# Kernel optimization log

Hardware: AMD Instinct MI355X
Metric: run time of the kernel (lower is better)

Reference implementation:

```python
"""One inference step of a hybrid flow-matching backbone (Hymba-style parallel head groups:
bidirectional RWKV-7 time mixing + chunked gMLP spatial gating, SwiGLU channel mixer, adaLN
modulation, context as an un-noised prefix sharing the trunk weights).

Inputs:
  x_prompt    (BATCH, SEQ, D_MODEL)          context tokens of new requests (group i)
  x_sample    (DEC_BATCH, DEC_SEQ, D_MODEL)  noisy latent tokens on a GRID_W-wide grid (group ii)
  state_rwkv  (DEC_BATCH, DEPTH, 2, N_HEADS_A, HEAD_A, HEAD_A) cached final context-scan states
              of group (ii) (axis 2: 0 = forward scan, 1 = backward scan; matrix S[v, k])
  c           (DEC_BATCH, D_MODEL)           conditioning vector of the latent requests
  c_ctx       (D_MODEL,)                     learned conditioning vector for context tokens
  + per-layer weights stacked on a leading DEPTH axis.
Outputs (tuple):
  y_prompt        (BATCH, SEQ, D_MODEL)          context stream after the last layer + final RMSNorm
  y_sample        (DEC_BATCH, DEC_SEQ, D_MODEL)  latent stream after the last layer + final RMSNorm
  new_state_rwkv  (BATCH, DEPTH, 2, N_HEADS_A, HEAD_A, HEAD_A) final context-scan states per layer
"""
import jax, jax.numpy as jnp
from jax import lax

D_MODEL = 2048
BATCH = 16
SEQ = 256
DEPTH = 4
DEC_BATCH = 4
DEC_SEQ = 4096

GRID_W = 64
D_MIX = D_MODEL
D_A = D_MIX // 2
HEAD_A = 64
N_HEADS_A = D_A // HEAD_A
D_B = D_MIX - D_A
N_GROUPS_B = 8
HEAD_B = D_B // N_GROUPS_B
CHUNK = 128
DECAY_LORA = 64
A_LORA = 64
GATE_LORA = 160
C_SHIFT = 3 * D_A + DECAY_LORA + A_LORA + GATE_LORA
P_IN = C_SHIFT + 2 * D_B
D_FF = -(-8 * D_MODEL // (3 * 256)) * 256
RMS_EPS = 1e-6
GN_EPS = HEAD_A * 1e-5
LN_EPS = 1e-5
F32 = jnp.float32


def _rmsnorm(x, g):
    xf = x.astype(F32)
    y = xf * lax.rsqrt(jnp.mean(xf * xf, axis=-1, keepdims=True) + RMS_EPS)
    return (y * g).astype(x.dtype)


def _shift_context(p, mu):
    prev = jnp.pad(p[:, :-1], ((0, 0), (1, 0), (0, 0)))
    nxt = jnp.pad(p[:, 1:], ((0, 0), (0, 1), (0, 0)))
    return p + mu[0] * (prev - p) + mu[1] * (nxt - p)


def _shift_grid(p, mu):
    B, T, C = p.shape
    rows = T // GRID_W
    g = p.reshape(B, rows, GRID_W, C)
    left = jnp.pad(g[:, :, :-1], ((0, 0), (0, 0), (1, 0), (0, 0)))
    right = jnp.pad(g[:, :, 1:], ((0, 0), (0, 0), (0, 1), (0, 0)))
    up = jnp.pad(g[:, :-1], ((0, 0), (1, 0), (0, 0), (0, 0)))
    down = jnp.pad(g[:, 1:], ((0, 0), (0, 1), (0, 0), (0, 0)))
    out = g + mu[0] * (left - g) + mu[1] * (right - g) + mu[2] * (up - g) + mu[3] * (down - g)
    return out.reshape(B, T, C)


def _delta_scan(r, w, k, v, aa, bb, s0, reverse):
    xs = tuple(jnp.moveaxis(t, 1, 0) for t in (r, w, k, v, aa, bb))

    def step(S, inp):
        r_t, w_t, k_t, v_t, a_t, b_t = inp
        sa = jnp.einsum('bhvk,bhk->bhv', S, a_t)
        S = S * w_t[:, :, None, :] + sa[..., None] * b_t[:, :, None, :] + v_t[..., None] * k_t[:, :, None, :]
        return S, jnp.einsum('bhvk,bhk->bhv', S, r_t)

    s_fin, ys = lax.scan(step, s0, xs, reverse=reverse)
    return jnp.moveaxis(ys, 0, 1), s_fin


def _group_norm(y, w, b):
    mean = jnp.mean(y, axis=-1, keepdims=True)
    yc = y - mean
    var = jnp.mean(yc * yc, axis=-1, keepdims=True)
    return yc * lax.rsqrt(var + GN_EPS) * w + b


def _rwkv7_bidir(p, s0, lp):
    dtype = p.dtype
    p = p.astype(F32)
    B, T, _ = p.shape
    r, k, v, wd, ad, gd = jnp.split(
        p, [D_A, 2 * D_A, 3 * D_A, 3 * D_A + DECAY_LORA, 3 * D_A + DECAY_LORA + A_LORA], axis=-1)
    heads = lambda t: t.reshape(B, T, N_HEADS_A, HEAD_A)
    kk = heads(k * lp['k_k'])
    kk = kk * lax.rsqrt(jnp.maximum(jnp.sum(kk * kk, axis=-1, keepdims=True), 1e-24))
    gate = jax.nn.sigmoid(gd) @ lp['g2']
    rh, vh = heads(r), heads(v)
    wt = jnp.tanh(wd)
    out = jnp.zeros((B, T, N_HEADS_A, HEAD_A), F32)
    finals = []
    for d in range(2):
        w_log = -jax.nn.softplus(-(lp['w0'][d] + wt @ lp['w2'][d])) - 0.5
        decay = heads(jnp.exp(-jnp.exp(w_log)))
        a = jax.nn.sigmoid(lp['a0'][d] + ad @ lp['a2'][d])
        kd = heads(k * (1.0 + (a - 1.0) * lp['k_a']))
        y, s_fin = _delta_scan(rh, decay, kd, vh, -kk, kk * heads(a),
                               s0[:, d].astype(F32), reverse=(d == 1))
        out = out + _group_norm(y, lp['gn_w'], lp['gn_b']) \
            + jnp.sum(rh * kd * lp['r_k'], axis=-1, keepdims=True) * vh
        finals.append(s_fin)
    o = (out.reshape(B, T, D_A) * gate).astype(dtype)
    return o, jnp.stack(finals, axis=1)


def _chunk_gmlp(p, lp):
    dtype = p.dtype
    B, T, _ = p.shape
    u, v = jnp.split(p, 2, axis=-1)
    v = v.astype(F32).reshape(B, T // CHUNK, CHUNK, N_GROUPS_B, HEAD_B)
    mean = jnp.mean(v, axis=-1, keepdims=True)
    vc = v - mean
    v = vc * lax.rsqrt(jnp.mean(vc * vc, axis=-1, keepdims=True) + LN_EPS) * lp['gmlp_ln_g'] + lp['gmlp_ln_b']
    s = jnp.einsum('gij,bnjgd->bnigd', lp['w_spatial'], v) + lp['b_spatial'].T[:, :, None]
    return (u * s.reshape(B, T, D_B)).astype(dtype)


def _layer(x, mod, s0, shift_fn, lp):
    sh1, sc1, g1, sh2, sc2, g2 = jnp.split(mod, 6, axis=-1)
    h = _rmsnorm(x, lp['norm1_g']) * (1.0 + sc1) + sh1
    p = h @ lp['w_in']
    o_a, s_fin = _rwkv7_bidir(shift_fn(p[..., :C_SHIFT], lp['mu_shift']), s0, lp)
    o_b = _chunk_gmlp(jax.nn.gelu(p[..., C_SHIFT:]), lp)
    x = x + g1 * (jnp.concatenate([o_a, o_b], axis=-1) @ lp['w_out'])
    h = _rmsnorm(x, lp['norm2_g']) * (1.0 + sc2) + sh2
    ff = (jax.nn.silu(h @ lp['w_ffn_gate']) * (h @ lp['w_ffn_up'])) @ lp['w_ffn_down']
    return x + g2 * ff, s_fin


def setup_inputs(seed: int = 0) -> dict:
    key = jax.random.key(seed)
    ks = jax.random.split(key, 32)
    nrm = lambda k, shape, s: jax.random.normal(k, shape, F32) * s
    L = DEPTH
    return {
        'x_prompt': nrm(ks[0], (BATCH, SEQ, D_MODEL), 1.0),
        'x_sample': nrm(ks[1], (DEC_BATCH, DEC_SEQ, D_MODEL), 1.0),
        'state_rwkv': nrm(ks[2], (DEC_BATCH, DEPTH, 2, N_HEADS_A, HEAD_A, HEAD_A), 1.0),
        'c': nrm(ks[3], (DEC_BATCH, D_MODEL), 1.0),
        'c_ctx': nrm(ks[4], (D_MODEL,), 1.0),
        'w_mod': nrm(ks[5], (L, D_MODEL, 6 * D_MODEL), 0.5 * D_MODEL ** -0.5),
        'b_mod': nrm(ks[6], (L, 6 * D_MODEL), 0.02),
        'norm1_g': 1.0 + nrm(ks[7], (L, D_MODEL), 0.05),
        'w_in': nrm(ks[8], (L, D_MODEL, P_IN), D_MODEL ** -0.5),
        'mu_shift': jax.random.uniform(ks[9], (L, 4, C_SHIFT), F32, 0.0, 0.5),
        'w0': jax.random.uniform(ks[10], (L, 2, D_A), F32, -4.0, 1.0),
        'w2': nrm(ks[11], (L, 2, DECAY_LORA, D_A), 0.5 * DECAY_LORA ** -0.5),
        'a0': nrm(ks[12], (L, 2, D_A), 0.5),
        'a2': nrm(ks[13], (L, 2, A_LORA, D_A), 0.5 * A_LORA ** -0.5),
        'g2': nrm(ks[14], (L, GATE_LORA, D_A), GATE_LORA ** -0.5),
        'k_k': 0.85 + nrm(ks[15], (L, D_A), 0.05),
        'k_a': 1.0 + nrm(ks[16], (L, D_A), 0.05),
        'r_k': nrm(ks[17], (L, N_HEADS_A, HEAD_A), 0.1),
        'gn_w': 1.0 + nrm(ks[18], (L, N_HEADS_A, HEAD_A), 0.05),
        'gn_b': nrm(ks[19], (L, N_HEADS_A, HEAD_A), 0.02),
        'gmlp_ln_g': 1.0 + nrm(ks[20], (L, N_GROUPS_B, HEAD_B), 0.05),
        'gmlp_ln_b': nrm(ks[21], (L, N_GROUPS_B, HEAD_B), 0.02),
        'w_spatial': nrm(ks[22], (L, N_GROUPS_B, CHUNK, CHUNK), CHUNK ** -0.5),
        'b_spatial': 1.0 + nrm(ks[23], (L, N_GROUPS_B, CHUNK), 0.05),
        'w_out': nrm(ks[24], (L, D_MIX, D_MODEL), D_MIX ** -0.5),
        'norm2_g': 1.0 + nrm(ks[25], (L, D_MODEL), 0.05),
        'w_ffn_gate': nrm(ks[26], (L, D_MODEL, D_FF), D_MODEL ** -0.5),
        'w_ffn_up': nrm(ks[27], (L, D_MODEL, D_FF), D_MODEL ** -0.5),
        'w_ffn_down': nrm(ks[28], (L, D_FF, D_MODEL), D_FF ** -0.5),
        'final_norm_g': 1.0 + nrm(ks[29], (D_MODEL,), 0.05),
    }


def reference(x_prompt, x_sample, state_rwkv, c, c_ctx, w_mod, b_mod, norm1_g, w_in, mu_shift,
              w0, w2, a0, a2, g2, k_k, k_a, r_k, gn_w, gn_b, gmlp_ln_g, gmlp_ln_b, w_spatial,
              b_spatial, w_out, norm2_g, w_ffn_gate, w_ffn_up, w_ffn_down, final_norm_g):
    x_ctx = x_prompt
    x_lat = x_sample
    s0_ctx = jnp.zeros((x_prompt.shape[0], 2, N_HEADS_A, HEAD_A, HEAD_A), F32)
    ctx_states = []
    for l in range(DEPTH):
        lp = {
            'norm1_g': norm1_g[l], 'w_in': w_in[l], 'mu_shift': mu_shift[l],
            'w0': w0[l], 'w2': w2[l], 'a0': a0[l], 'a2': a2[l], 'g2': g2[l],
            'k_k': k_k[l], 'k_a': k_a[l], 'r_k': r_k[l], 'gn_w': gn_w[l], 'gn_b': gn_b[l],
            'gmlp_ln_g': gmlp_ln_g[l], 'gmlp_ln_b': gmlp_ln_b[l],
            'w_spatial': w_spatial[l], 'b_spatial': b_spatial[l], 'w_out': w_out[l],
            'norm2_g': norm2_g[l], 'w_ffn_gate': w_ffn_gate[l], 'w_ffn_up': w_ffn_up[l],
            'w_ffn_down': w_ffn_down[l],
        }
        mod_ctx = (jax.nn.silu(c_ctx) @ w_mod[l] + b_mod[l])[None, None, :]
        mod_lat = (jax.nn.silu(c) @ w_mod[l] + b_mod[l])[:, None, :]
        x_ctx, s_ctx = _layer(x_ctx, mod_ctx, s0_ctx, _shift_context, lp)
        ctx_states.append(s_ctx)
        x_lat, _ = _layer(x_lat, mod_lat, state_rwkv[:, l], _shift_grid, lp)
    new_state_rwkv = jnp.stack(ctx_states, axis=1).astype(x_prompt.dtype)
    y_prompt = _rmsnorm(x_ctx, final_norm_g)
    y_sample = _rmsnorm(x_lat, final_norm_g)
    return (y_prompt, y_sample, new_state_rwkv)
```

## Files before the change

### kernel.hip

```cpp
#include <hip/hip_runtime.h>
#include <cstdio>
#include <cstdint>

#ifndef PROBE_DUP
#define PROBE_DUP -1
#endif
#ifndef PROBE_SUB
#define PROBE_SUB 0
#endif
#ifndef MK_N_LAUNCHES
#define MK_N_LAUNCHES 1
#endif

namespace pg8 {
#define PG8_LAS __attribute__((address_space(3)))
typedef unsigned short bf16_t;
typedef short bf16x8 __attribute__((ext_vector_type(8)));
typedef float f32x4 __attribute__((ext_vector_type(4)));
typedef unsigned u32x4 __attribute__((ext_vector_type(4)));
constexpr int BM = 256, BK = 64, HALF = 128, HTB = HALF * BK * 2  , STAGE_BYTES = 8 * HTB, NXCD = 8, WGM = 8;

__host__ __device__ __forceinline__ int lds_byte(int r, int c) { const int st = (r >> 4) * 2 + (c >> 5), rr = r & 15, cc = c & 31, ob = rr * 64 + cc * 2; return st * 1024 + (ob ^ (((ob >> 9) & 1) << 5)); }
__host__ __device__ __forceinline__ void stage_rc(int b, int& R, int& C) { const int st = b / 1024, sb = b % 1024, swz = sb ^ (((sb >> 9) & 1) << 5); R = (st >> 1) * 16 + swz / 64; C = (st & 1) * 32 + (swz % 64) / 2; }
__host__ __device__ __forceinline__ int perm32(int rho) { const int n = rho >> 4, i = rho & 15; return 8 * (i >> 2) + 4 * n + (i & 3); }
// ... 161 lines not shown
constexpr int PIN = CSH + 2 * DB;
constexpr int PINP = 5632;
constexpr int DFF = 5632, NGU = 2 * DFF;
constexpr int MODW = 6 * D;
constexpr float RMS_EPS = 1e-6f, GN_EPS = 64.0f * 1e-5f, LN_EPS = 1e-5f;

constexpr size_t MiB = 1u << 20;
constexpr size_t WS_CTL = 0, CTL_ZERO_BYTES = 1 * MiB;
constexpr size_t WS_MOD = 1 * MiB;
constexpr size_t WS_W2T = 2 * MiB;
constexpr size_t WS_A2T = 3 * MiB;
constexpr size_t WS_G2T = 4 * MiB;
constexpr size_t WS_WSP = 6 * MiB;
constexpr size_t WS_BONUS = 7 * MiB;
constexpr size_t SZ_WIN = (size_t)PINP * D * 2, SZ_WOUT = (size_t)D * D * 2, SZ_WGU = (size_t)NGU * D * 2, SZ_WD = (size_t)D * DFF * 2;
constexpr size_t WS_WIN = 16 * MiB;
constexpr size_t WS_WOUT = WS_WIN + NL * SZ_WIN;
constexpr size_t WS_WGU = WS_WOUT + NL * SZ_WOUT;
constexpr size_t WS_WD = WS_WGU + NL * SZ_WGU;
constexpr size_t WS_H = WS_WD + NL * SZ_WD;
constexpr size_t WS_O = WS_H + (size_t)M * D * 2;
constexpr size_t WS_P = WS_O + (size_t)M * D * 2;
constexpr size_t WS_PS = WS_P + (size_t)M * PINP * 2;
constexpr size_t SZ_T16 = (size_t)M * DA * 2;
constexpr size_t WS_GATE = WS_PS + (size_t)M * CSH * 2;
constexpr size_t SZ_CH = (size_t)(M / 64) * NH * 2 * 8192;
constexpr size_t WS_PST = WS_GATE + SZ_T16;
constexpr size_t WS_NCT = WS_PST + SZ_CH;
constexpr size_t WS_PYT = WS_NCT + SZ_CH;
constexpr size_t WS_QYT = WS_PYT + SZ_CH;
constexpr size_t WS_VTG = WS_QYT + SZ_CH;
constexpr size_t WS_SC = WS_VTG + SZ_CH;
constexpr size_t WS_LORA = WS_SC + SZ_CH;
constexpr size_t WS_END1 = WS_LORA + (size_t)M * 288 * 2;
constexpr size_t WS_HID = WS_GATE;
constexpr size_t WS_END = WS_END1 > WS_HID + (size_t)M * DFF * 2 ? WS_END1 : WS_HID + (size_t)M * DFF * 2;
constexpr int CW_BAR = 4096;
constexpr int CW_SPLIT = 16384;
static_assert((CW_SPLIT + NL * 640 * 64) * 4 <= (int)CTL_ZERO_BYTES, "control words inside the memset region");

constexpr int RING_BYTES = 131072;
constexpr int LDSCTL_OFF = 15 * 9216, MISC_OFF = LDSCTL_OFF + 320;
constexpr int LDS_BYTES = 147456;

#define GAS __attribute__((address_space(1)))
#define LAS __attribute__((address_space(3)))
typedef unsigned short bf16;
typedef float f32x4 __attribute__((ext_vector_type(4)));
typedef float f32x2 __attribute__((ext_vector_type(2)));
typedef short bf16x8 __attribute__((ext_vector_type(8)));
typedef unsigned u32x4 __attribute__((ext_vector_type(4)));
typedef unsigned u32x2 __attribute__((ext_vector_type(2)));
#define LDS_WAIT() asm volatile("s_waitcnt lgkmcnt(0)" ::: "memory")
#define VM_WAIT() asm volatile("s_waitcnt vmcnt(0)" ::: "memory")
__device__ __forceinline__ unsigned f2bf(float f) { unsigned u = __builtin_bit_cast(unsigned, f); return (u + 0x7fffu + ((u >> 16) & 1u)) >> 16; }
typedef __bf16 bf16x2_t __attribute__((ext_vector_type(2)));
__device__ __forceinline__ unsigned pk2(float lo, float hi) { return __builtin_bit_cast(unsigned, __builtin_convertvector((f32x2){lo, hi}, bf16x2_t)); }
__device__ __forceinline__ float bf2f(unsigned short b) { return __uint_as_float(((unsigned)b) << 16); }
__device__ __forceinline__ void unpack8(const u32x4 q, float (&f)[8]) {
    f[0] = __uint_as_float(q.x << 16); f[1] = __uint_as_float(q.x & 0xffff0000u); f[2] = __uint_as_float(q.y << 16); f[3] = __uint_as_float(q.y & 0xffff0000u);
    f[4] = __uint_as_float(q.z << 16); f[5] = __uint_as_float(q.z & 0xffff0000u); f[6] = __uint_as_float(q.w << 16); f[7] = __uint_as_float(q.w & 0xffff0000u); }
__device__ __forceinline__ u32x4 pack8(const float (&f)[8]) { u32x4 o; o.x = pk2(f[0], f[1]); o.y = pk2(f[2], f[3]); o.z = pk2(f[4], f[5]); o.w = pk2(f[6], f[7]); return o; }
__device__ __forceinline__ float fsigmoid(float x) { return __builtin_amdgcn_rcpf(1.0f + __expf(-x)); }
__device__ __forceinline__ float ftanh(float x) { return 1.0f - 2.0f * __builtin_amdgcn_rcpf(1.0f + __expf(2.0f * x)); }
__device__ __forceinline__ float gelu_tanh(float x) { const float u = 1.5957691216057308f * (x + 0.044715f * x * x * x); return x * __builtin_amdgcn_rcpf(1.0f + __expf(-u)); }
__device__ __forceinline__ int hw_lane() { int l; asm volatile("v_mbcnt_lo_u32_b32 %0, -1, 0\n\tv_mbcnt_hi_u32_b32 %0, -1, %0" : "=v"(l)); return l; }
#define SHX(v, X) __int_as_float(__builtin_amdgcn_ds_bpermute((lane ^ (X)) << 2, __float_as_int(v)))
// ... 73 lines not shown
    const float* in[30];
    float* out; unsigned char* ws;
    int ph_lo, ph_hi, li, pad;
};
enum { I_XP = 0, I_XS, I_STATE, I_C, I_CCTX, I_WMOD, I_BMOD, I_N1G, I_WIN, I_MU, I_W0, I_W2, I_A0, I_A2, I_G2, I_KK, I_KA, I_RK, I_GNW, I_GNB, I_LNG, I_LNB, I_WSP, I_BSP, I_WOUT, I_N2G, I_WG, I_WU, I_WD, I_FNG };

struct Frame {
    LAS unsigned char* lds;
    int tid, lane, wave, G, bx;
    const float* const* in;
    float* out; unsigned char* ws;
};

struct EpiP {
    static constexpr bool PERM = true, AFTER_DRAIN = false;
    bf16* O; int ldc; int gelu_from;
    __device__ __forceinline__ void operator()(const f32x4 (&acc)[2][2][4][2], const pg8::Unit& u, int wr, int wc, int fr, int fq) const {
        const int row0 = u.pm * 256 + wr * 64 + fr, col0 = u.pn * 256 + wc * 32 + 8 * fq;
#pragma unroll
        for (int ai = 0; ai < 2; ++ai)
#pragma unroll
            for (int m = 0; m < 4; ++m) { bf16* rowp = O + (size_t)(row0 + ai * 128 + m * 16) * ldc + col0;
#pragma unroll
                for (int bj = 0; bj < 2; ++bj) { f32x4 v0 = acc[ai][bj][m][0], v1 = acc[ai][bj][m][1];
                    if (col0 + bj * 128 >= gelu_from) {
#pragma unroll
                        for (int j = 0; j < 4; ++j) { v0[j] = gelu_tanh(v0[j]); v1[j] = gelu_tanh(v1[j]); } }
                    u32x4 w; w.x = pg8::cvt_pk_bf16(v0[0], v0[1]); w.y = pg8::cvt_pk_bf16(v0[2], v0[3]); w.z = pg8::cvt_pk_bf16(v1[0], v1[1]); w.w = pg8::cvt_pk_bf16(v1[2], v1[3]);
                    *(u32x4*)(rowp + bj * 128) = w; } }
    }
};
struct EpiRes {
    static constexpr bool PERM = false, AFTER_DRAIN = false;
    const float* xlo; const float* xhi; float* xout; const float* modl; int goff;
    __device__ __forceinline__ void operator()(const f32x4 (&acc)[2][2][4][2], const pg8::Unit& u, int wr, int wc, int fr, int fq) const {
        const int pm = u.pm; const int midx = pm < 16 ? 0 : 1 + ((pm - 16) >> 4);
        const float* gv = modl + (size_t)midx * MODW + goff;
        const float* base = pm < 16 ? xlo + (size_t)pm * 256 * D : xhi + (size_t)(pm - 16) * 256 * D;
        float* ob = xout + (size_t)pm * 256 * D;
        const bool half = u.bh >= 0;
        const int col0 = u.pn * 256 + (u.bh > 0 ? 128 : 0) + wc * 32 + 4 * fq;
        f32x4 gvv[2][2];
#pragma unroll
        for (int bj = 0; bj < 2; ++bj)
#pragma unroll
            for (int n = 0; n < 2; ++n) gvv[bj][n] = (bj == 1 && half) ? (f32x4){0.f, 0.f, 0.f, 0.f} : *(const f32x4*)(gv + col0 + bj * 128 + n * 16);
        const size_t rbase = (size_t)(wr * 64 + fr) * D + col0;
        f32x4 xr[8][2][2];
#define ER_LOAD(g_) do { const size_t off_ = rbase + (size_t)(((g_) >> 2) * 128 + ((g_) & 3) * 16) * D; \
            _Pragma("unroll") for (int bj = 0; bj < 2; ++bj) { if (bj == 1 && half) continue; _Pragma("unroll") for (int n = 0; n < 2; ++n) xr[g_][bj][n] = *(const f32x4*)(base + off_ + bj * 128 + n * 16); } } while (0)
        ER_LOAD(0); ER_LOAD(1); ER_LOAD(2);
        asm volatile("" ::: "memory");
#pragma unroll
        for (int g = 0; g < 8; ++g) { const int ai = g >> 2, m = g & 3; const size_t off = rbase + (size_t)(ai * 128 + m * 16) * D;
#pragma unroll
            for (int bj = 0; bj < 2; ++bj) { if (bj == 1 && half) continue;
#pragma unroll
                for (int n = 0; n < 2; ++n) *(f32x4*)(ob + off + bj * 128 + n * 16) = xr[g][bj][n] + gvv[bj][n] * acc[ai][bj][m][n]; }
            asm volatile("" ::: "memory");
            if (g + 3 < 8) { ER_LOAD(g + 3); }
            asm volatile("" ::: "memory"); }
#undef ER_LOAD
    }
};
struct EpiSwi {
    static constexpr bool PERM = true, AFTER_DRAIN = false;
    bf16* O; int ldc;
    __device__ __forceinline__ void operator()(const f32x4 (&acc)[2][2][4][2], const pg8::Unit& u, int wr, int wc, int fr, int fq) const {
        const int row0 = u.pm * 256 + wr * 64 + fr, col0 = u.pn * 128 + wc * 32 + 8 * fq;
#pragma unroll
        for (int ai = 0; ai < 2; ++ai)
#pragma unroll
            for (int m = 0; m < 4; ++m) { bf16* rowp = O + (size_t)(row0 + ai * 128 + m * 16) * ldc + col0;
                float h[8];
#pragma unroll
                for (int n = 0; n < 2; ++n)
#pragma unroll
                    for (int j = 0; j < 4; ++j) { const float gt = acc[ai][0][m][n][j], up = acc[ai][1][m][n][j]; h[n * 4 + j] = gt * fsigmoid(gt) * up; }
                u32x4 w; w.x = pg8::cvt_pk_bf16(h[0], h[1]); w.y = pg8::cvt_pk_bf16(h[2], h[3]); w.z = pg8::cvt_pk_bf16(h[4], h[5]); w.w = pg8::cvt_pk_bf16(h[6], h[7]);
                *(u32x4*)rowp = w; }
    }
};

template <int MAP>
__device__ __forceinline__ void tr_item(const float* W, int K, int N, bf16* WT, LAS float* scr, int item, int lane) {
    const int nblk = N / 32, kb = item / nblk, nb = item % nblk, k0 = 64 * kb, n0 = 32 * nb;
#pragma unroll 8
    for (int i = 0; i < 32; ++i) { const int kk = 2 * i + (lane >> 5); scr[kk * 33 + (lane & 31)] = W[(size_t)(k0 + kk) * N + n0 + (lane & 31)]; }
    LDS_WAIT(); asm volatile("" ::: "memory");
    const int c = lane & 7;
#pragma unroll
// ... 24 lines not shown
      for (int i = gt; i < NL * 2 * 1024 * 64; i += NGT) { const int k = i & 63, n = (i >> 6) & 1023, ld = i >> 16;
          w2t[i] = (bf16)f2bf(F.in[I_W2][((size_t)ld * 64 + k) * 1024 + n]); a2t[i] = (bf16)f2bf(F.in[I_A2][((size_t)ld * 64 + k) * 1024 + n]); }
      for (int i = gt; i < NL * 1024 * 160; i += NGT) { const int k = i % 160, n = (i / 160) & 1023, l = i / (160 * 1024);
          g2t[i] = (bf16)f2bf(F.in[I_G2][((size_t)l * 160 + k) * 1024 + n]); }
      for (int i = gt; i < NL * 8 * 128 * 128; i += NGT) wsp[i] = (bf16)f2bf(F.in[I_WSP][i]); }
    __syncthreads();
    { LAS float* sv = (LAS float*)F.lds;
      LAS float* red = (LAS float*)(F.lds + 40960);
      for (int i = tid; i < 5 * D; i += 512) { const int r = i / D, k = i % D; const float c = r == 0 ? F.in[I_CCTX][k] : F.in[I_C][(r - 1) * D + k]; sv[i] = c * fsigmoid(c); }
      __syncthreads();
      float* mod = (float*)(F.ws + WS_MOD);
      const int c4 = tid & 15, kg = tid >> 4;
      for (int item = bx; item < NL * (MODW / 64); item += G) {
          const int l = item / (MODW / 64), n0 = (item % (MODW / 64)) * 64;
          const float* W = F.in[I_WMOD] + (size_t)l * D * MODW + n0 + 4 * c4;
          f32x4 a[5];
#pragma unroll
          for (int r = 0; r < 5; ++r) a[r] = (f32x4){0.f, 0.f, 0.f, 0.f};
#pragma unroll 4
          for (int i = 0; i < 64; ++i) { const int k = i * 32 + kg; const f32x4 w = *(const f32x4*)(W + (size_t)k * MODW);
#pragma unroll
              for (int r = 0; r < 5; ++r) a[r] += w * sv[r * D + k]; }
#pragma unroll
          for (int r = 0; r < 5; ++r) *(LAS f32x4*)(red + (kg * 5 + r) * 64 + 4 * c4) = a[r];
          __syncthreads();
          if (tid < 320) { const int r = tid >> 6, n = tid & 63; float s = 0.f;
#pragma unroll 8
              for (int g = 0; g < 32; ++g) s += red[(g * 5 + r) * 64 + n];
              mod[((size_t)l * 5 + r) * MODW + n0 + n] = s + F.in[I_BMOD][(size_t)l * MODW + n0 + n]; }
          __syncthreads();
      } }
}

__device__ __forceinline__ void p_adaln(Frame& F, int l, int which, const float* xlo, const float* xhi) {
    PH_LOCALS(F); PH_LAYER(l);
    const int gw = bx * NWAVES + wave, NGW = G * NWAVES;
    const float* ng = (which == 0 ? F.in[I_N1G] : F.in[I_N2G]) + (size_t)l * D;
    const int shoff = which == 0 ? 0 : 3 * D, scoff = shoff + D;
    const float* mod = (const float*)(F.ws + WS_MOD);
    bf16* H = (bf16*)(F.ws + WS_H);
    const int rpw = (M + NGW - 1) / NGW, rbeg = gw * rpw, rend = rbeg + rpw < M ? rbeg + rpw : M;
    f32x4 ca[8], cb[8], nx[8]; int mcur = -1;
#define AL_ROWPTR(row_) ((row_) < MCTX ? xlo + (size_t)(row_) * D : xhi + (size_t)((row_) - MCTX) * D)
    if (rbeg < rend) { const float* xr = AL_ROWPTR(rbeg);
#pragma unroll
        for (int j = 0; j < 8; ++j) nx[j] = *(const f32x4*)(xr + 4 * lane + 256 * j); }
    for (int row = rbeg; row < rend; ++row) {
        const int midx = row < MCTX ? 0 : 1 + ((row - MCTX) >> 12);
        if (midx != mcur) { mcur = midx; const float* md = mod + ((size_t)l * 5 + midx) * MODW;
#pragma unroll
            for (int j = 0; j < 8; ++j) { const int c = 4 * lane + 256 * j; ca[j] = *(const f32x4*)(ng + c) * (*(const f32x4*)(md + scoff + c) + 1.0f); cb[j] = *(const f32x4*)(md + shoff + c); } }
        f32x4 v[8]; float ss = 0.f;
#pragma unroll
        for (int j = 0; j < 8; ++j) { v[j] = nx[j]; ss += (v[j].x * v[j].x + v[j].y * v[j].y) + (v[j].z * v[j].z + v[j].w * v[j].w); }
        { const int nr = row + 1 < rend ? row + 1 : row; const float* xr = AL_ROWPTR(nr);
#pragma unroll
          for (int j = 0; j < 8; ++j) nx[j] = *(const f32x4*)(xr + 4 * lane + 256 * j); }
        WAVE_SUM(ss); const float rstd = 1.0f / sqrtf(ss * (1.0f / D) + RMS_EPS);
#pragma unroll
        for (int j = 0; j < 8; ++j) { const int c = 4 * lane + 256 * j;
            const f32x4 o = v[j] * rstd * ca[j] + cb[j];
            u32x2 w; w.x = pk2(o.x, o.y); w.y = pk2(o.z, o.w);
            *(u32x2*)(H + (size_t)row * D + c) = w; }
    }
#undef AL_ROWPTR
}

__device__ __forceinline__ void load_shifted8(const bf16* P, const float* mu, int row, int col, float (&o)[8]) {
    float g[8]; unpack8(*(const u32x4*)(P + (size_t)row * PINP + col), g);
    float a[8];
#pragma unroll
    for (int j = 0; j < 8; ++j) a[j] = g[j];
    int nrow[4]; bool has[4]; int nn;
    if (row < MCTX) { const int t = row & 255; nn = 2; nrow[0] = row - 1; has[0] = t > 0; nrow[1] = row + 1; has[1] = t < 255; nrow[2] = row; has[2] = false; nrow[3] = row; has[3] = false; }
    else { const int t = (row - MCTX) & 4095, gc = t & 63, gr = t >> 6; nn = 4;
        nrow[0] = row - 1; has[0] = gc > 0; nrow[1] = row + 1; has[1] = gc < 63; nrow[2] = row - 64; has[2] = gr > 0; nrow[3] = row + 64; has[3] = gr < 63; }
#pragma unroll
    for (int q = 0; q < 4; ++q) {
        if (q < nn) {
            float nb[8];
            if (has[q]) unpack8(*(const u32x4*)(P + (size_t)nrow[q] * PINP + col), nb);
            else {
#pragma unroll
                for (int j = 0; j < 8; ++j) nb[j] = 0.f; }
            const f32x4 m0 = *(const f32x4*)(mu + q * CSH + col), m1 = *(const f32x4*)(mu + q * CSH + col + 4);
#pragma unroll
            for (int j = 0; j < 4; ++j) { a[j] += m0[j] * (nb[j] - g[j]); a[4 + j] += m1[j] * (nb[4 + j] - g[4 + j]); }
        }
    }
#pragma unroll
    for (int j = 0; j < 8; ++j) o[j] = a[j];
}
__device__ __forceinline__ void p_shift(Frame& F, int l) {
    PH_LOCALS(F); PH_LAYER(l);
    const bf16* P = (const bf16*)(F.ws + WS_P); bf16* PS = (bf16*)(F.ws + WS_PS); bf16* LORA = (bf16*)(F.ws + WS_LORA);
    const float* mu = F.in[I_MU] + (size_t)l * 4 * CSH;
    constexpr int CG = CSH / 8;
    if (tid >= CG) return;
// ... 486 lines not shown
        _Pragma("unroll") for (int vtile = 0; vtile < 4; ++vtile) { f32x4 a = F4Z; \
            a = __builtin_amdgcn_mfma_f32_16x16x32_bf16(fa[vtile][0], fb[0], a, 0, 0, 0); a = __builtin_amdgcn_mfma_f32_16x16x32_bf16(fa[vtile][1], fb[1], a, 0, 0, 0); \
            a = __builtin_amdgcn_mfma_f32_16x16x32_bf16(frag_tr(VT0 + d * 64 * LD16, 0, 16 * vtile, fr, fq), fb[2], a, 0, 0, 0); a = __builtin_amdgcn_mfma_f32_16x16x32_bf16(frag_tr(VT0 + d * 64 * LD16, 32, 16 * vtile, fr, fq), fb[3], a, 0, 0, 0); \
            acc[vtile] = a; s += (a[0] + a[1]) + (a[2] + a[3]); } \
        if ((next_) < NIT) CC_ISSUE((next_), fa, fb, pv, pg, pb0, pb1); \
        s += SHX(s, 16); s += SHX(s, 32); \
        const float mean = s * (1.0f / 64.0f); float qv = 0.f; \
        _Pragma("unroll") for (int vtile = 0; vtile < 4; ++vtile) { acc[vtile] = acc[vtile] - mean; const f32x4 a = acc[vtile]; qv += (a[0] * a[0] + a[1] * a[1]) + (a[2] * a[2] + a[3] * a[3]); } \
        qv += SHX(qv, 16); qv += SHX(qv, 32); \
        const float rstd = 1.0f / sqrtf(qv * (1.0f / 64.0f) + GN_EPS); \
        const int tau = 16 * nb + fr, pos = d ? 63 - tau : tau; \
        LAS float* Yd = (LAS float*)(lds + d * 17408); \
        _Pragma("unroll") for (int vtile = 0; vtile < 4; ++vtile) { const int v0 = 16 * vtile + 4 * fq; \
            *(LAS f32x4*)(Yd + pos * LD32 + v0) = acc[vtile] * rstd * gnw[vtile] + gnb[vtile]; } \
        LBAR(); \
        { const int pos2 = tid >> 3, c8 = (tid & 7) * 8, row = R0 + pos2, chn = 64 * h + c8; \
          const LAS float* Y0 = (const LAS float*)lds; const LAS float* Y1 = (const LAS float*)(lds + 17408); \
          float v[8], gt[8], o[8]; unpack8(cv, v); unpack8(cgt, gt); \
          const f32x4 y00 = *(const LAS f32x4*)(Y0 + pos2 * LD32 + c8), y01 = *(const LAS f32x4*)(Y0 + pos2 * LD32 + c8 + 4), y10 = *(const LAS f32x4*)(Y1 + pos2 * LD32 + c8), y11 = *(const LAS f32x4*)(Y1 + pos2 * LD32 + c8 + 4); \
          _Pragma("unroll") for (int j = 0; j < 4; ++j) { o[j] = (y00[j] + y10[j] + bon * v[j]) * gt[j]; o[4 + j] = (y01[j] + y11[j] + bon * v[4 + j]) * gt[4 + j]; } \
          *(u32x4*)(O + (size_t)row * D + chn) = pack8(o); } \
        LBAR(); } while (0)
    if (bx < NIT) CC_ISSUE(bx, fa0, fb0, pv0, pg0, pb00, pb01);
    for (int item = bx; item < NIT; item += G) {
        CC_BODY(item, fa0, fb0, pv0, pg0, pb00, pb01, item + G);
    }
#undef CC_BODY
#undef CC_ISSUE
}

__device__ __forceinline__ void p_final(Frame& F) {
    PH_LOCALS(F);
    const int gw = bx * NWAVES + wave, NGW = G * NWAVES;
    const float* fg = F.in[I_FNG];
    f32x4 fgv[8];
#pragma unroll
    for (int j = 0; j < 8; ++j) fgv[j] = *(const f32x4*)(fg + 4 * lane + 256 * j);
    for (int row = gw; row < M; row += NGW) {
        float* xr = F.out + (size_t)row * D;
        f32x4 v[8]; float ss = 0.f;
#pragma unroll
        for (int j = 0; j < 8; ++j) { v[j] = *(const f32x4*)(xr + 4 * lane + 256 * j); ss += (v[j].x * v[j].x + v[j].y * v[j].y) + (v[j].z * v[j].z + v[j].w * v[j].w); }
        WAVE_SUM(ss); const float rstd = 1.0f / sqrtf(ss * (1.0f / D) + RMS_EPS);
#pragma unroll
        for (int j = 0; j < 8; ++j) { const int c = 4 * lane + 256 * j; *(f32x4*)(xr + c) = v[j] * rstd * fgv[j]; }
    }
}

constexpr int PH_PER_LAYER = 10, N_PHASES = 2 + NL * PH_PER_LAYER;
__global__ void __launch_bounds__(NWAVES * 64, 2) hymba_fwd(Args args) {
    extern __shared__ __attribute__((aligned(16))) unsigned char lds[];
    Frame F;
    F.lds = (LAS unsigned char*)lds;
    F.tid = threadIdx.x; F.lane = F.tid & 63; F.wave = __builtin_amdgcn_readfirstlane(F.tid >> 6);
    F.G = gridDim.x; F.bx = blockIdx.x;
    F.in = args.in; F.out = args.out; F.ws = args.ws;
    for (int u = F.tid; u < (LDS_BYTES - LDSCTL_OFF) / 4; u += NWAVES * 64) ((LAS unsigned*)(F.lds + LDSCTL_OFF))[u] = 0u;
    __syncthreads();
    volatile LAS unsigned* MISC = (volatile LAS unsigned*)(F.lds + MISC_OFF);
    unsigned* barw = (unsigned*)(F.ws + WS_CTL) + CW_BAR;
    XcdBarrier bar; bar.bar = barw; bar.x = 0; bar.st = nullptr;
    if (MK_N_LAUNCHES == 1) bar = xcd_barrier_post(barw, MISC + 8);
    const int lo = args.ph_lo, hi = args.ph_hi;
#define IN(k) (lo <= (k) && (k) < hi)
#define SEAM(k) do { if (MK_N_LAUNCHES == 1 && IN(k) && IN((k) + 1)) xcd_barrier(bar); } while (0)

    for (int rep = 0; rep < ((PROBE_DUP == 30) ? 2 : 1); ++rep)
    if (IN(0)) { p0_prologue(F); __syncthreads(); } SEAM(0);
    bf16* H = (bf16*)(F.ws + WS_H); bf16* O = (bf16*)(F.ws + WS_O); bf16* P = (bf16*)(F.ws + WS_P); bf16* HID = (bf16*)(F.ws + WS_HID);
    const float* mod = (const float*)(F.ws + WS_MOD);
    for (int l = 0; l < NL; ++l) {
        const int pb = 1 + l * PH_PER_LAYER;
        const float* xlo = l == 0 ? F.in[I_XP] : F.out; const float* xhi = l == 0 ? F.in[I_XS] : F.out + (size_t)MCTX * D;
        float* dummy = (float*)(F.ws + WS_P);
        for (int rep = 0; rep < ((PROBE_DUP == 7) ? 2 : 1); ++rep)
        if (IN(pb + 0)) { p_adaln(F, l, 0, xlo, xhi); } SEAM(pb + 0);
        for (int rep = 0; rep < ((PROBE_DUP == 1 || PROBE_DUP == 20) ? 2 : 1); ++rep)
        if (IN(pb + 1)) { pg8::Gemm g{H, (const bf16*)(F.ws + WS_WIN + l * SZ_WIN), M, PINP, D}; pg8::StaticOrder S; { int cb_ = F.bx, cg_ = F.G; asm volatile("" : "+s"(cb_), "+s"(cg_)); S.init(M, PINP, cg_, cb_, D); }
            EpiP E{P, PINP, CSH}; pg8::gemm_phase<EpiP, pg8::StaticOrder, true, true>(F.lds, g, S, E, F.wave); } SEAM(pb + 1);
        for (int rep = 0; rep < ((PROBE_DUP == 2) ? 2 : 1); ++rep)
        if (IN(pb + 2)) { p_shift(F, l); } SEAM(pb + 2);
        if (IN(pb + 3)) { for (int rep = 0; rep < ((PROBE_DUP == 3) ? 2 : 1); ++rep) p_chunkA(F, l); } SEAM(pb + 3);
        for (int rep = 0; rep < ((PROBE_DUP == 4) ? 2 : 1); ++rep)
        if (IN(pb + 4)) { p_chunkB(F, l);
            for (int rep = 0; rep < ((PROBE_DUP == 13) ? 2 : 1); ++rep) p_gmlp(F, l, F.G > 64 ? (F.bx >= 64 ? F.bx - 64 : -1) : F.bx, F.G > 64 ? F.G - 64 : F.G); } SEAM(pb + 4);
        for (int rep = 0; rep < ((PROBE_DUP == 5) ? 2 : 1); ++rep)
        if (IN(pb + 5)) { p_chunkC(F, l); } SEAM(pb + 5);
        if ((PROBE_DUP == 6 || PROBE_DUP == 20) && IN(pb + 6)) { pg8::Gemm g{O, (const bf16*)(F.ws + WS_WOUT + l * SZ_WOUT), M, D, D}; pg8::StaticOrder S; { int cb_ = F.bx, cg_ = F.G; asm volatile("" : "+s"(cb_), "+s"(cg_)); S.init(M, D, cg_, cb_, D); }
            EpiRes E{xlo, xhi, dummy, mod + (size_t)l * 5 * MODW, 2 * D}; pg8::gemm_phase<EpiRes, pg8::StaticOrder, true, true>(F.lds, g, S, E, F.wave); }
        if (IN(pb + 6)) { pg8::Gemm g{O, (const bf16*)(F.ws + WS_WOUT + l * SZ_WOUT), M, D, D}; pg8::FullRoundsOrder S; pg8::TailHalfOrder S2; { int cb_ = F.bx, cg_ = F.G; asm volatile("" : "+s"(cb_), "+s"(cg_)); S.init(M, D, cg_, cb_, D); S2.init(M, D, cg_, cb_, D); }
            EpiRes E{xlo, xhi, F.out, mod + (size_t)l * 5 * MODW, 2 * D}; pg8::gemm_phase<EpiRes, pg8::FullRoundsOrder, true, true>(F.lds, g, S, E, F.wave);
            pg8::gemm_phase<EpiRes, pg8::TailHalfOrder, true, true, true>(F.lds, g, S2, E, F.wave); } SEAM(pb + 6);
        for (int rep = 0; rep < ((PROBE_DUP == 7) ? 2 : 1); ++rep)
        if (IN(pb + 7)) { p_adaln(F, l, 1, F.out, F.out + (size_t)MCTX * D); } SEAM(pb + 7);
        for (int rep = 0; rep < ((PROBE_DUP == 8 || PROBE_DUP == 20) ? 2 : 1); ++rep)
        if (IN(pb + 8)) { pg8::Gemm g{H, (const bf16*)(F.ws + WS_WGU + l * SZ_WGU), M, NGU, D}; pg8::StaticOrder S; { int cb_ = F.bx, cg_ = F.G; asm volatile("" : "+s"(cb_), "+s"(cg_)); S.init(M, NGU, cg_, cb_, D); }
            EpiSwi E{HID, DFF}; pg8::gemm_phase<EpiSwi, pg8::StaticOrder, true, true>(F.lds, g, S, E, F.wave); } SEAM(pb + 8);
        if ((PROBE_DUP == 9 || PROBE_DUP == 20) && IN(pb + 9)) { pg8::Gemm g{HID, (const bf16*)(F.ws + WS_WD + l * SZ_WD), M, D, DFF}; pg8::StaticOrder S; { int cb_ = F.bx, cg_ = F.G; asm volatile("" : "+s"(cb_), "+s"(cg_)); S.init(M, D, cg_, cb_, DFF); }
            EpiRes E{F.out, F.out + (size_t)MCTX * D, dummy, mod + (size_t)l * 5 * MODW, 5 * D}; pg8::gemm_phase<EpiRes, pg8::StaticOrder, true, true>(F.lds, g, S, E, F.wave); }
        if (IN(pb + 9)) { pg8::Gemm g{HID, (const bf16*)(F.ws + WS_WD + l * SZ_WD), M, D, DFF}; pg8::FullRoundsOrder S; pg8::TailHalfOrder S2; { int cb_ = F.bx, cg_ = F.G; asm volatile("" : "+s"(cb_), "+s"(cg_)); S.init(M, D, cg_, cb_, DFF); S2.init(M, D, cg_, cb_, DFF); }
            EpiRes E{F.out, F.out + (size_t)MCTX * D, F.out, mod + (size_t)l * 5 * MODW, 5 * D}; pg8::gemm_phase<EpiRes, pg8::FullRoundsOrder, true, true>(F.lds, g, S, E, F.wave);
            pg8::gemm_phase<EpiRes, pg8::TailHalfOrder, true, true, true>(F.lds, g, S2, E, F.wave); } SEAM(pb + 9);
    }
    if (IN(N_PHASES - 1)) { p_final(F); }
#undef IN
#undef SEAM
}

extern "C" void kernel_launch(void* const* d_in, const int* in_sizes, int n_in, void* d_out, int out_size, void* d_ws, size_t ws_size, hipStream_t stream) {
    static int grid = 0;
    if (grid == 0) {
        if (n_in != 30 || ws_size < WS_END) { fprintf(stderr, "kernel_launch: need 30 inputs and >= %zu bytes of workspace; got n_in %d, ws %zu\n", (size_t)WS_END, n_in, ws_size); grid = -1; return; }
        int dev = 0, cus = 0, per_cu = 0;
        if (hipGetDevice(&dev) != hipSuccess || hipDeviceGetAttribute(&cus, hipDeviceAttributeMultiprocessorCount, dev) != hipSuccess) { grid = -1; return; }
        if (hipFuncSetAttribute((const void*)hymba_fwd, hipFuncAttributeMaxDynamicSharedMemorySize, LDS_BYTES) != hipSuccess) { fprintf(stderr, "kernel_launch: hipFuncSetAttribute failed\n"); grid = -1; return; }
        if (hipOccupancyMaxActiveBlocksPerMultiprocessor(&per_cu, (const void*)hymba_fwd, NWAVES * 64, LDS_BYTES) != hipSuccess || per_cu < 1)
            fprintf(stderr, "kernel_launch: note: occupancy query reports %d workgroups per CU\n", per_cu);
        (void)hipGetLastError();
        grid = cus;
    }
    if (grid < 0) return;
    if (hipMemsetAsync((char*)d_ws + WS_CTL, 0, CTL_ZERO_BYTES, stream) != hipSuccess) return;
    Args a{};
    for (int i = 0; i < 30; ++i) a.in[i] = (const float*)d_in[i];
    a.out = (float*)d_out; a.ws = (unsigned char*)d_ws; a.pad = 0;
    if (MK_N_LAUNCHES == 1) {
        a.ph_lo = 0; a.ph_hi = N_PHASES; a.li = 0;
        hipLaunchKernelGGL(hymba_fwd, dim3(grid), dim3(NWAVES * 64), LDS_BYTES, stream, a);
    } else {
        for (int k = 0; k < N_PHASES; ++k) { a.ph_lo = k; a.ph_hi = k + 1; a.li = k;
            hipLaunchKernelGGL(hymba_fwd, dim3(grid), dim3(NWAVES * 64), LDS_BYTES, stream, a); }
    }
}
```

Measured before the change: 10.53 ms.

## Keep residual stream in bf16 workspace instead of fp32 output buffer

The residual stream between layers is now kept as bf16 in a new workspace region rather than as fp32 in the output buffer. The residual GEMM epilogues, both adaLN norm phases and the final RMSNorm read and write this bf16 copy, with fp32 inputs read only at layer 0. This roughly halves residual-stream memory traffic. In exchange, accumulated residuals are rounded to bf16 after every sublayer, which may lose precision against the reference.

```diff
diff --git a/kernel.hip b/kernel.hip
--- a/kernel.hip
+++ b/kernel.hip
@@ -217,7 +217,8 @@
 constexpr size_t WS_VTG = WS_QYT + SZ_CH;
 constexpr size_t WS_SC = WS_VTG + SZ_CH;
 constexpr size_t WS_LORA = WS_SC + SZ_CH;
-constexpr size_t WS_END1 = WS_LORA + (size_t)M * 288 * 2;
+constexpr size_t WS_X = WS_LORA + (size_t)M * 288 * 2;
+constexpr size_t WS_END1 = WS_X + (size_t)M * D * 2;
 constexpr size_t WS_HID = WS_GATE;
 constexpr size_t WS_END = WS_END1 > WS_HID + (size_t)M * DFF * 2 ? WS_END1 : WS_HID + (size_t)M * DFF * 2;
 constexpr int CW_BAR = 4096;
@@ -357,12 +358,14 @@
 };
 struct EpiRes {
     static constexpr bool PERM = false, AFTER_DRAIN = false;
-    const float* xlo; const float* xhi; float* xout; const float* modl; int goff;
+    const float* xlo; const float* xhi; const bf16* xb_in; bf16* xb_out; const float* modl; int goff;
     __device__ __forceinline__ void operator()(const f32x4 (&acc)[2][2][4][2], const pg8::Unit& u, int wr, int wc, int fr, int fq) const {
         const int pm = u.pm; const int midx = pm < 16 ? 0 : 1 + ((pm - 16) >> 4);
         const float* gv = modl + (size_t)midx * MODW + goff;
+        const bool f32in = xb_in == nullptr;
         const float* base = pm < 16 ? xlo + (size_t)pm * 256 * D : xhi + (size_t)(pm - 16) * 256 * D;
-        float* ob = xout + (size_t)pm * 256 * D;
+        const bf16* bbase = xb_in + (size_t)pm * 256 * D;
+        bf16* ob = xb_out + (size_t)pm * 256 * D;
         const bool half = u.bh >= 0;
         const int col0 = u.pn * 256 + (u.bh > 0 ? 128 : 0) + wc * 32 + 4 * fq;
         f32x4 gvv[2][2];
@@ -371,9 +374,11 @@
 #pragma unroll
             for (int n = 0; n < 2; ++n) gvv[bj][n] = (bj == 1 && half) ? (f32x4){0.f, 0.f, 0.f, 0.f} : *(const f32x4*)(gv + col0 + bj * 128 + n * 16);
         const size_t rbase = (size_t)(wr * 64 + fr) * D + col0;
-        f32x4 xr[8][2][2];
+        u32x4 xr[8][2][2];
 #define ER_LOAD(g_) do { const size_t off_ = rbase + (size_t)(((g_) >> 2) * 128 + ((g_) & 3) * 16) * D; \
-            _Pragma("unroll") for (int bj = 0; bj < 2; ++bj) { if (bj == 1 && half) continue; _Pragma("unroll") for (int n = 0; n < 2; ++n) xr[g_][bj][n] = *(const f32x4*)(base + off_ + bj * 128 + n * 16); } } while (0)
+            _Pragma("unroll") for (int bj = 0; bj < 2; ++bj) { if (bj == 1 && half) continue; _Pragma("unroll") for (int n = 0; n < 2; ++n) { \
+                if (f32in) xr[g_][bj][n] = *(const u32x4*)(base + off_ + bj * 128 + n * 16); \
+                else { const u32x2 t_ = *(const u32x2*)(bbase + off_ + bj * 128 + n * 16); xr[g_][bj][n].x = t_.x; xr[g_][bj][n].y = t_.y; } } } } while (0)
         ER_LOAD(0); ER_LOAD(1); ER_LOAD(2);
         asm volatile("" ::: "memory");
 #pragma unroll
@@ -381,7 +386,11 @@
 #pragma unroll
             for (int bj = 0; bj < 2; ++bj) { if (bj == 1 && half) continue;
 #pragma unroll
-                for (int n = 0; n < 2; ++n) *(f32x4*)(ob + off + bj * 128 + n * 16) = xr[g][bj][n] + gvv[bj][n] * acc[ai][bj][m][n]; }
+                for (int n = 0; n < 2; ++n) { const u32x4 r = xr[g][bj][n];
+                    const f32x4 xo = f32in ? (f32x4){__uint_as_float(r.x), __uint_as_float(r.y), __uint_as_float(r.z), __uint_as_float(r.w)}
+                                           : (f32x4){__uint_as_float(r.x << 16), __uint_as_float(r.x & 0xffff0000u), __uint_as_float(r.y << 16), __uint_as_float(r.y & 0xffff0000u)};
+                    const f32x4 xn = xo + gvv[bj][n] * acc[ai][bj][m][n];
+                    u32x2 w; w.x = pg8::cvt_pk_bf16(xn[0], xn[1]); w.y = pg8::cvt_pk_bf16(xn[2], xn[3]); *(u32x2*)(ob + off + bj * 128 + n * 16) = w; } }
             asm volatile("" ::: "memory");
             if (g + 3 < 8) { ER_LOAD(g + 3); }
             asm volatile("" ::: "memory"); }
@@ -472,7 +481,7 @@
       } }
 }
 
-__device__ __forceinline__ void p_adaln(Frame& F, int l, int which, const float* xlo, const float* xhi) {
+__device__ __forceinline__ void p_adaln(Frame& F, int l, int which, const float* xlo, const float* xhi, const bf16* xb) {
     PH_LOCALS(F); PH_LAYER(l);
     const int gw = bx * NWAVES + wave, NGW = G * NWAVES;
     const float* ng = (which == 0 ? F.in[I_N1G] : F.in[I_N2G]) + (size_t)l * D;
@@ -480,30 +489,58 @@
     const float* mod = (const float*)(F.ws + WS_MOD);
     bf16* H = (bf16*)(F.ws + WS_H);
     const int rpw = (M + NGW - 1) / NGW, rbeg = gw * rpw, rend = rbeg + rpw < M ? rbeg + rpw : M;
-    f32x4 ca[8], cb[8], nx[8]; int mcur = -1;
+    f32x4 ca[8], cb[8]; int mcur = -1;
+    if (xb == nullptr) {
+        f32x4 nx[8];
 #define AL_ROWPTR(row_) ((row_) < MCTX ? xlo + (size_t)(row_) * D : xhi + (size_t)((row_) - MCTX) * D)
-    if (rbeg < rend) { const float* xr = AL_ROWPTR(rbeg);
-#pragma unroll
-        for (int j = 0; j < 8; ++j) nx[j] = *(const f32x4*)(xr + 4 * lane + 256 * j); }
-    for (int row = rbeg; row < rend; ++row) {
-        const int midx = row < MCTX ? 0 : 1 + ((row - MCTX) >> 12);
-        if (midx != mcur) { mcur = midx; const float* md = mod + ((size_t)l * 5 + midx) * MODW;
-#pragma unroll
-            for (int j = 0; j < 8; ++j) { const int c = 4 * lane + 256 * j; ca[j] = *(const f32x4*)(ng + c) * (*(const f32x4*)(md + scoff + c) + 1.0f); cb[j] = *(const f32x4*)(md + shoff + c); } }
-        f32x4 v[8]; float ss = 0.f;
-#pragma unroll
-        for (int j = 0; j < 8; ++j) { v[j] = nx[j]; ss += (v[j].x * v[j].x + v[j].y * v[j].y) + (v[j].z * v[j].z + v[j].w * v[j].w); }
-        { const int nr = row + 1 < rend ? row + 1 : row; const float* xr = AL_ROWPTR(nr);
-#pragma unroll
-          for (int j = 0; j < 8; ++j) nx[j] = *(const f32x4*)(xr + 4 * lane + 256 * j); }
-        WAVE_SUM(ss); const float rstd = 1.0f / sqrtf(ss * (1.0f / D) + RMS_EPS);
-#pragma unroll
-        for (int j = 0; j < 8; ++j) { const int c = 4 * lane + 256 * j;
-            const f32x4 o = v[j] * rstd * ca[j] + cb[j];
-            u32x2 w; w.x = pk2(o.x, o.y); w.y = pk2(o.z, o.w);
-            *(u32x2*)(H + (size_t)row * D + c) = w; }
-    }
+        if (rbeg < rend) { const float* xr = AL_ROWPTR(rbeg);
+#pragma unroll
+            for (int j = 0; j < 8; ++j) nx[j] = *(const f32x4*)(xr + 4 * lane + 256 * j); }
+        for (int row = rbeg; row < rend; ++row) {
+            const int midx = row < MCTX ? 0 : 1 + ((row - MCTX) >> 12);
+            if (midx != mcur) { mcur = midx; const float* md = mod + ((size_t)l * 5 + midx) * MODW;
+#pragma unroll
+                for (int j = 0; j < 8; ++j) { const int c = 4 * lane + 256 * j; ca[j] = *(const f32x4*)(ng + c) * (*(const f32x4*)(md + scoff + c) + 1.0f); cb[j] = *(const f32x4*)(md + shoff + c); } }
+            f32x4 v[8]; float ss = 0.f;
+#pragma unroll
+            for (int j = 0; j < 8; ++j) { v[j] = nx[j]; ss += (v[j].x * v[j].x + v[j].y * v[j].y) + (v[j].z * v[j].z + v[j].w * v[j].w); }
+            { const int nr = row + 1 < rend ? row + 1 : row; const float* xr = AL_ROWPTR(nr);
+#pragma unroll
+              for (int j = 0; j < 8; ++j) nx[j] = *(const f32x4*)(xr + 4 * lane + 256 * j); }
+            WAVE_SUM(ss); const float rstd = 1.0f / sqrtf(ss * (1.0f / D) + RMS_EPS);
+#pragma unroll
+            for (int j = 0; j < 8; ++j) { const int c = 4 * lane + 256 * j;
+                const f32x4 o = v[j] * rstd * ca[j] + cb[j];
+                u32x2 w; w.x = pk2(o.x, o.y); w.y = pk2(o.z, o.w);
+                *(u32x2*)(H + (size_t)row * D + c) = w; }
+        }
 #undef AL_ROWPTR
+    } else {
+        u32x4 nx[4];
+        if (rbeg < rend) { const bf16* xr = xb + (size_t)rbeg * D;
+#pragma unroll
+            for (int j = 0; j < 4; ++j) nx[j] = *(const u32x4*)(xr + 8 * lane + 512 * j); }
+        for (int row = rbeg; row < rend; ++row) {
+            const int midx = row < MCTX ? 0 : 1 + ((row - MCTX) >> 12);
+            if (midx != mcur) { mcur = midx; const float* md = mod + ((size_t)l * 5 + midx) * MODW;
+#pragma unroll
+                for (int j = 0; j < 8; ++j) { const int c = 8 * lane + 512 * (j >> 1) + 4 * (j & 1); ca[j] = *(const f32x4*)(ng + c) * (*(const f32x4*)(md + scoff + c) + 1.0f); cb[j] = *(const f32x4*)(md + shoff + c); } }
+            float v[4][8]; float ss = 0.f;
+#pragma unroll
+            for (int j = 0; j < 4; ++j) { unpack8(nx[j], v[j]);
+#pragma unroll
+                for (int e = 0; e < 8; ++e) ss += v[j][e] * v[j][e]; }
+            { const int nr = row + 1 < rend ? row + 1 : row; const bf16* xr = xb + (size_t)nr * D;
+#pragma unroll
+              for (int j = 0; j < 4; ++j) nx[j] = *(const u32x4*)(xr + 8 * lane + 512 * j); }
+            WAVE_SUM(ss); const float rstd = 1.0f / sqrtf(ss * (1.0f / D) + RMS_EPS);
+#pragma unroll
+            for (int j = 0; j < 4; ++j) { float o[8];
+#pragma unroll
+                for (int e = 0; e < 4; ++e) { o[e] = v[j][e] * rstd * ca[2 * j][e] + cb[2 * j][e]; o[4 + e] = v[j][4 + e] * rstd * ca[2 * j + 1][e] + cb[2 * j + 1][e]; }
+                *(u32x4*)(H + (size_t)row * D + 8 * lane + 512 * j) = pack8(o); }
+        }
+    }
 }
 
 __device__ __forceinline__ void load_shifted8(const bf16* P, const float* mu, int row, int col, float (&o)[8]) {
@@ -1056,18 +1093,22 @@
 __device__ __forceinline__ void p_final(Frame& F) {
     PH_LOCALS(F);
     const int gw = bx * NWAVES + wave, NGW = G * NWAVES;
-    const float* fg = F.in[I_FNG];
+    const float* fg = F.in[I_FNG]; const bf16* X = (const bf16*)(F.ws + WS_X);
     f32x4 fgv[8];
 #pragma unroll
-    for (int j = 0; j < 8; ++j) fgv[j] = *(const f32x4*)(fg + 4 * lane + 256 * j);
+    for (int j = 0; j < 8; ++j) fgv[j] = *(const f32x4*)(fg + 8 * lane + 512 * (j >> 1) + 4 * (j & 1));
     for (int row = gw; row < M; row += NGW) {
-        float* xr = F.out + (size_t)row * D;
-        f32x4 v[8]; float ss = 0.f;
-#pragma unroll
-        for (int j = 0; j < 8; ++j) { v[j] = *(const f32x4*)(xr + 4 * lane + 256 * j); ss += (v[j].x * v[j].x + v[j].y * v[j].y) + (v[j].z * v[j].z + v[j].w * v[j].w); }
+        const bf16* xr = X + (size_t)row * D; float* orow = F.out + (size_t)row * D;
+        float v[4][8]; float ss = 0.f;
+#pragma unroll
+        for (int j = 0; j < 4; ++j) { unpack8(*(const u32x4*)(xr + 8 * lane + 512 * j), v[j]);
+#pragma unroll
+            for (int e = 0; e < 8; ++e) ss += v[j][e] * v[j][e]; }
         WAVE_SUM(ss); const float rstd = 1.0f / sqrtf(ss * (1.0f / D) + RMS_EPS);
 #pragma unroll
-        for (int j = 0; j < 8; ++j) { const int c = 4 * lane + 256 * j; *(f32x4*)(xr + c) = v[j] * rstd * fgv[j]; }
+        for (int j = 0; j < 4; ++j) { const int c = 8 * lane + 512 * j;
+            *(f32x4*)(orow + c) = (f32x4){v[j][0], v[j][1], v[j][2], v[j][3]} * rstd * fgv[2 * j];
+            *(f32x4*)(orow + c + 4) = (f32x4){v[j][4], v[j][5], v[j][6], v[j][7]} * rstd * fgv[2 * j + 1]; }
     }
 }
 
@@ -1095,10 +1136,10 @@
     const float* mod = (const float*)(F.ws + WS_MOD);
     for (int l = 0; l < NL; ++l) {
         const int pb = 1 + l * PH_PER_LAYER;
-        const float* xlo = l == 0 ? F.in[I_XP] : F.out; const float* xhi = l == 0 ? F.in[I_XS] : F.out + (size_t)MCTX * D;
+        const float* xlo = F.in[I_XP]; const float* xhi = F.in[I_XS]; bf16* XS = (bf16*)(F.ws + WS_X);
         float* dummy = (float*)(F.ws + WS_P);
         for (int rep = 0; rep < ((PROBE_DUP == 7) ? 2 : 1); ++rep)
-        if (IN(pb + 0)) { p_adaln(F, l, 0, xlo, xhi); } SEAM(pb + 0);
+        if (IN(pb + 0)) { p_adaln(F, l, 0, xlo, xhi, l == 0 ? nullptr : XS); } SEAM(pb + 0);
         for (int rep = 0; rep < ((PROBE_DUP == 1 || PROBE_DUP == 20) ? 2 : 1); ++rep)
         if (IN(pb + 1)) { pg8::Gemm g{H, (const bf16*)(F.ws + WS_WIN + l * SZ_WIN), M, PINP, D}; pg8::StaticOrder S; { int cb_ = F.bx, cg_ = F.G; asm volatile("" : "+s"(cb_), "+s"(cg_)); S.init(M, PINP, cg_, cb_, D); }
             EpiP E{P, PINP, CSH}; pg8::gemm_phase<EpiP, pg8::StaticOrder, true, true>(F.lds, g, S, E, F.wave); } SEAM(pb + 1);
@@ -1111,19 +1152,19 @@
         for (int rep = 0; rep < ((PROBE_DUP == 5) ? 2 : 1); ++rep)
         if (IN(pb + 5)) { p_chunkC(F, l); } SEAM(pb + 5);
         if ((PROBE_DUP == 6 || PROBE_DUP == 20) && IN(pb + 6)) { pg8::Gemm g{O, (const bf16*)(F.ws + WS_WOUT + l * SZ_WOUT), M, D, D}; pg8::StaticOrder S; { int cb_ = F.bx, cg_ = F.G; asm volatile("" : "+s"(cb_), "+s"(cg_)); S.init(M, D, cg_, cb_, D); }
-            EpiRes E{xlo, xhi, dummy, mod + (size_t)l * 5 * MODW, 2 * D}; pg8::gemm_phase<EpiRes, pg8::StaticOrder, true, true>(F.lds, g, S, E, F.wave); }
+            EpiRes E{xlo, xhi, l == 0 ? nullptr : XS, (bf16*)dummy, mod + (size_t)l * 5 * MODW, 2 * D}; pg8::gemm_phase<EpiRes, pg8::StaticOrder, true, true>(F.lds, g, S, E, F.wave); }
         if (IN(pb + 6)) { pg8::Gemm g{O, (const bf16*)(F.ws + WS_WOUT + l * SZ_WOUT), M, D, D}; pg8::FullRoundsOrder S; pg8::TailHalfOrder S2; { int cb_ = F.bx, cg_ = F.G; asm volatile("" : "+s"(cb_), "+s"(cg_)); S.init(M, D, cg_, cb_, D); S2.init(M, D, cg_, cb_, D); }
-            EpiRes E{xlo, xhi, F.out, mod + (size_t)l * 5 * MODW, 2 * D}; pg8::gemm_phase<EpiRes, pg8::FullRoundsOrder, true, true>(F.lds, g, S, E, F.wave);
+            EpiRes E{xlo, xhi, l == 0 ? nullptr : XS, XS, mod + (size_t)l * 5 * MODW, 2 * D}; pg8::gemm_phase<EpiRes, pg8::FullRoundsOrder, true, true>(F.lds, g, S, E, F.wave);
             pg8::gemm_phase<EpiRes, pg8::TailHalfOrder, true, true, true>(F.lds, g, S2, E, F.wave); } SEAM(pb + 6);
         for (int rep = 0; rep < ((PROBE_DUP == 7) ? 2 : 1); ++rep)
-        if (IN(pb + 7)) { p_adaln(F, l, 1, F.out, F.out + (size_t)MCTX * D); } SEAM(pb + 7);
+        if (IN(pb + 7)) { p_adaln(F, l, 1, xlo, xhi, XS); } SEAM(pb + 7);
         for (int rep = 0; rep < ((PROBE_DUP == 8 || PROBE_DUP == 20) ? 2 : 1); ++rep)
         if (IN(pb + 8)) { pg8::Gemm g{H, (const bf16*)(F.ws + WS_WGU + l * SZ_WGU), M, NGU, D}; pg8::StaticOrder S; { int cb_ = F.bx, cg_ = F.G; asm volatile("" : "+s"(cb_), "+s"(cg_)); S.init(M, NGU, cg_, cb_, D); }
             EpiSwi E{HID, DFF}; pg8::gemm_phase<EpiSwi, pg8::StaticOrder, true, true>(F.lds, g, S, E, F.wave); } SEAM(pb + 8);
         if ((PROBE_DUP == 9 || PROBE_DUP == 20) && IN(pb + 9)) { pg8::Gemm g{HID, (const bf16*)(F.ws + WS_WD + l * SZ_WD), M, D, DFF}; pg8::StaticOrder S; { int cb_ = F.bx, cg_ = F.G; asm volatile("" : "+s"(cb_), "+s"(cg_)); S.init(M, D, cg_, cb_, DFF); }
-            EpiRes E{F.out, F.out + (size_t)MCTX * D, dummy, mod + (size_t)l * 5 * MODW, 5 * D}; pg8::gemm_phase<EpiRes, pg8::StaticOrder, true, true>(F.lds, g, S, E, F.wave); }
+            EpiRes E{xlo, xhi, XS, (bf16*)dummy, mod + (size_t)l * 5 * MODW, 5 * D}; pg8::gemm_phase<EpiRes, pg8::StaticOrder, true, true>(F.lds, g, S, E, F.wave); }
         if (IN(pb + 9)) { pg8::Gemm g{HID, (const bf16*)(F.ws + WS_WD + l * SZ_WD), M, D, DFF}; pg8::FullRoundsOrder S; pg8::TailHalfOrder S2; { int cb_ = F.bx, cg_ = F.G; asm volatile("" : "+s"(cb_), "+s"(cg_)); S.init(M, D, cg_, cb_, DFF); S2.init(M, D, cg_, cb_, DFF); }
-            EpiRes E{F.out, F.out + (size_t)MCTX * D, F.out, mod + (size_t)l * 5 * MODW, 5 * D}; pg8::gemm_phase<EpiRes, pg8::FullRoundsOrder, true, true>(F.lds, g, S, E, F.wave);
+            EpiRes E{xlo, xhi, XS, XS, mod + (size_t)l * 5 * MODW, 5 * D}; pg8::gemm_phase<EpiRes, pg8::FullRoundsOrder, true, true>(F.lds, g, S, E, F.wave);
             pg8::gemm_phase<EpiRes, pg8::TailHalfOrder, true, true, true>(F.lds, g, S2, E, F.wave); } SEAM(pb + 9);
     }
     if (IN(N_PHASES - 1)) { p_final(F); }
```

New measurement: 10.30 ms. 1.02x faster.
